# Kernel tuning notes

Measured on AMD Instinct MI355X. Metric: run time of the kernel, lower is better.

Reference implementation:

```python
"""Hybrid diffusion / flow-matching backbone layer over latent tokens.

One trunk layer with two parallel token mixers merged Griffin-style by per-channel
sigmoid gates, followed by a squared-ReLU MLP. Context tokens form an un-noised prefix
processed by the same weights. Context tokens are modulated by c_ctx and read only context.
Latent tokens are modulated by c and read latent plus context tokens.

Inputs:
  x     (BATCH, SEQ, D_MODEL)      noisy latent tokens (flattened grid, GRID_W columns)
  c     (BATCH, D_MODEL)           per-sample conditioning vector
  ctx   (BATCH, CTX_LEN, D_MODEL)  context tokens (no grid, no position)
  c_ctx (D_MODEL,)                 learned constant modulation vector for context tokens
  per-layer parameters stacked along a leading DEPTH axis
Output:
  (BATCH, SEQ, D_MODEL) latent stream after DEPTH layers
"""
import math
import jax, jax.numpy as jnp
from jax import lax

D_MODEL = 2048
BATCH = 4
SEQ = 8192
DEPTH = 1

CTX_LEN = 256
GRID_W = 64

ATTN_HEADS = 8
ATTN_HEAD_DIM = 64
ATTN_VALUE_DIM = 2 * ATTN_HEAD_DIM
ATTN_WIDTH = ATTN_HEADS * ATTN_VALUE_DIM
QK_WIDTH = 2 * ATTN_HEADS * ATTN_HEAD_DIM
ROPE_THETA = 10000.0
Q_BLOCK = 128

POOL_WINDOWS = (2, 4, 8, 16)
POOL_GROUPS = len(POOL_WINDOWS)
POOL_WIDTH = D_MODEL // 2
POOL_GROUP_DIM = POOL_WIDTH // POOL_GROUPS

N_BRANCHES = 2
D_FF = 4 * D_MODEL
EPS = 1e-6

Q_OFF = 0
K_OFF = Q_OFF + QK_WIDTH
V_OFF = K_OFF + QK_WIDTH
P_OFF = V_OFF + ATTN_WIDTH
G_OFF = P_OFF + POOL_WIDTH
IN_WIDTH = G_OFF + N_BRANCHES * D_MODEL


def rmsnorm(x, w):
    xf = x.astype(jnp.float32)
    y = xf * lax.rsqrt(jnp.mean(xf * xf, axis=-1, keepdims=True) + EPS)
    return (y * w.astype(jnp.float32)).astype(x.dtype)


def modulate(x, w, shift, scale):
    return rmsnorm(x, w) * (1 + scale) + shift


def split_qk(t):
    B, L, _ = t.shape
    return t.reshape(B, L, 2 * ATTN_HEADS, ATTN_HEAD_DIM).transpose(0, 2, 1, 3)


def split_v(t):
    B, L, _ = t.shape
    return t.reshape(B, L, ATTN_HEADS, ATTN_VALUE_DIM).transpose(0, 2, 1, 3)


def axial_rope(x, row, col):
    half = x.shape[-1] // 2
    inv_freq = ROPE_THETA ** (-jnp.arange(0, half, 2, dtype=jnp.float32) / half)

    def rot(xa, pos):
        ang = pos.astype(jnp.float32)[:, None] * inv_freq[None, :]
        cos, sin = jnp.cos(ang), jnp.sin(ang)
        x1, x2 = xa[..., : half // 2], xa[..., half // 2:]
        return jnp.concatenate([x1 * cos - x2 * sin, x1 * sin + x2 * cos], axis=-1)

    xf = x.astype(jnp.float32)
    out = jnp.concatenate([rot(xf[..., :half], row), rot(xf[..., half:], col)], axis=-1)
    return out.astype(x.dtype)


def diff_attention(q, k, v, lam):
    B, _, Lq, dh = q.shape
    Lk = k.shape[2]
    nblk = Lq // Q_BLOCK
    qb = q.reshape(B, 2 * ATTN_HEADS, nblk, Q_BLOCK, dh).transpose(2, 0, 1, 3, 4)
    scale = dh ** -0.5

    def block(qi):
        s = jnp.einsum('bhqd,bhkd->bhqk', qi, k, preferred_element_type=jnp.float32) * scale
        p = jax.nn.softmax(s, axis=-1).reshape(B, ATTN_HEADS, 2, Q_BLOCK, Lk)
        a = (p[:, :, 0] - lam * p[:, :, 1]).astype(v.dtype)
        return jnp.einsum('bhqk,bhkd->bqhd', a, v)

    o = lax.map(block, qb)
    return o.transpose(1, 0, 2, 3, 4).reshape(B, Lq, ATTN_HEADS, ATTN_VALUE_DIM)


def multiscale_pool(u, pool_w, pool_scale):
    B, L, _ = u.shape
    uf = u.astype(jnp.float32)
    cs = jnp.pad(jnp.cumsum(uf, axis=1), ((0, 0), (1, 0), (0, 0)))
    t = jnp.arange(L)
    outs = []
    for g, w in enumerate(POOL_WINDOWS):
        sl = slice(g * POOL_GROUP_DIM, (g + 1) * POOL_GROUP_DIM)
        lo = jnp.clip(t - w // 2, 0, L)
        hi = jnp.clip(t + w - w // 2, 0, L)
        csg = cs[..., sl]
        mean = (csg[:, hi] - csg[:, lo]) / (hi - lo).astype(jnp.float32)[None, :, None]
        outs.append(mean - uf[..., sl])
    d = jnp.stack(outs, axis=2).astype(u.dtype)
    y = jnp.einsum('blgc,gcd->blgd', d, pool_w).reshape(B, L, POOL_WIDTH)
    return y * pool_scale


def token_mixer(q, k_all, v_all, pool_in, gate_logits, lam, lam_init, subln_w,
                pool_w, pool_scale, w_a_up, w_b_up, w_o):
    B, L = pool_in.shape[:2]
    heads = diff_attention(q, k_all, v_all, lam)
    heads = rmsnorm(heads, subln_w) * (1.0 - lam_init)
    y_a = heads.reshape(B, L, ATTN_WIDTH) @ w_a_up
    y_b = multiscale_pool(pool_in, pool_w, pool_scale) @ w_b_up
    g = jax.nn.sigmoid(gate_logits.astype(jnp.float32)).astype(y_a.dtype)
    g_a, g_b = g[..., :D_MODEL], g[..., D_MODEL:]
    return (g_a * y_a + g_b * y_b) @ w_o


def sq_relu_mlp(h, w1, w2):
    return jnp.square(jax.nn.relu(h @ w1)) @ w2


def setup_inputs(seed: int = 0) -> dict:
    key = jax.random.key(seed)
    ks = jax.random.split(key, 24)
    f32 = jnp.float32

    def nrm(k, shape, scale):
        return jax.random.normal(k, shape, f32) * scale

    return {
        "x": nrm(ks[0], (BATCH, SEQ, D_MODEL), 1.0),
        "c": nrm(ks[1], (BATCH, D_MODEL), 1.0),
        "ctx": nrm(ks[2], (BATCH, CTX_LEN, D_MODEL), 1.0),
        "c_ctx": nrm(ks[3], (D_MODEL,), 1.0),
        "w_mod": nrm(ks[4], (DEPTH, D_MODEL, 6 * D_MODEL), D_MODEL ** -0.5),
        "b_mod": nrm(ks[5], (DEPTH, 6 * D_MODEL), 0.02),
        "norm_attn_w": 1.0 + nrm(ks[6], (DEPTH, D_MODEL), 0.1),
        "w_in": nrm(ks[7], (DEPTH, D_MODEL, IN_WIDTH), D_MODEL ** -0.5),
        "q_norm_w": 1.0 + nrm(ks[8], (DEPTH, ATTN_HEAD_DIM), 0.1),
        "k_norm_w": 1.0 + nrm(ks[9], (DEPTH, ATTN_HEAD_DIM), 0.1),
        "lambda_q1": nrm(ks[10], (DEPTH, ATTN_HEAD_DIM), 0.1),
        "lambda_k1": nrm(ks[11], (DEPTH, ATTN_HEAD_DIM), 0.1),
        "lambda_q2": nrm(ks[12], (DEPTH, ATTN_HEAD_DIM), 0.1),
        "lambda_k2": nrm(ks[13], (DEPTH, ATTN_HEAD_DIM), 0.1),
        "subln_w": 1.0 + nrm(ks[14], (DEPTH, ATTN_VALUE_DIM), 0.1),
        "pool_w": nrm(ks[15], (DEPTH, POOL_GROUPS, POOL_GROUP_DIM, POOL_GROUP_DIM), POOL_GROUP_DIM ** -0.5),
        "pool_scale": 1.0 + nrm(ks[16], (DEPTH, POOL_WIDTH), 0.1),
        "w_a_up": nrm(ks[17], (DEPTH, ATTN_WIDTH, D_MODEL), ATTN_WIDTH ** -0.5),
        "w_b_up": nrm(ks[18], (DEPTH, POOL_WIDTH, D_MODEL), POOL_WIDTH ** -0.5),
        "w_o": nrm(ks[19], (DEPTH, D_MODEL, D_MODEL), D_MODEL ** -0.5),
        "norm_mlp_w": 1.0 + nrm(ks[20], (DEPTH, D_MODEL), 0.1),
        "w_ff1": nrm(ks[21], (DEPTH, D_MODEL, D_FF), D_MODEL ** -0.5),
        "w_ff2": nrm(ks[22], (DEPTH, D_FF, D_MODEL), D_FF ** -0.5),
    }


def reference(x, c, ctx, c_ctx, w_mod, b_mod, norm_attn_w, w_in, q_norm_w, k_norm_w,
              lambda_q1, lambda_k1, lambda_q2, lambda_k2, subln_w, pool_w, pool_scale,
              w_a_up, w_b_up, w_o, norm_mlp_w, w_ff1, w_ff2):
    L = x.shape[1]
    rows = L // GRID_W
    row = jnp.repeat(jnp.arange(rows), GRID_W)
    col = jnp.tile(jnp.arange(GRID_W), rows)

    x_ctx = ctx
    for l in range(DEPTH):
        last = l == DEPTH - 1
        lam_init = 0.8 - 0.6 * math.exp(-0.3 * l)
        lam = (jnp.exp(jnp.sum(lambda_q1[l].astype(jnp.float32) * lambda_k1[l].astype(jnp.float32)))
               - jnp.exp(jnp.sum(lambda_q2[l].astype(jnp.float32) * lambda_k2[l].astype(jnp.float32)))
               + lam_init)

        mod = (jax.nn.silu(c) @ w_mod[l] + b_mod[l])[:, None, :]
        sa, ca, ga, sm, cm, gm = jnp.split(mod, 6, axis=-1)
        mod_c = jax.nn.silu(c_ctx) @ w_mod[l] + b_mod[l]
        sa_c, ca_c, ga_c, sm_c, cm_c, gm_c = jnp.split(mod_c, 6, axis=-1)

        h_c = modulate(x_ctx, norm_attn_w[l], sa_c, ca_c)
        if last:
            p_c_kv = h_c @ w_in[l][:, K_OFF:P_OFF]
        else:
            p_c = h_c @ w_in[l]
            p_c_kv = p_c[..., K_OFF:P_OFF]
        k_c = rmsnorm(split_qk(p_c_kv[..., :QK_WIDTH]), k_norm_w[l])
        v_c = split_v(p_c_kv[..., QK_WIDTH:])

        h = modulate(x, norm_attn_w[l], sa, ca)
        p = h @ w_in[l]
        q = axial_rope(rmsnorm(split_qk(p[..., Q_OFF:K_OFF]), q_norm_w[l]), row, col)
        k = axial_rope(rmsnorm(split_qk(p[..., K_OFF:V_OFF]), k_norm_w[l]), row, col)
        v = split_v(p[..., V_OFF:P_OFF])
        k_all = jnp.concatenate([k, k_c], axis=2)
        v_all = jnp.concatenate([v, v_c], axis=2)
        mix = token_mixer(q, k_all, v_all, p[..., P_OFF:G_OFF], p[..., G_OFF:], lam, lam_init,
                          subln_w[l], pool_w[l], pool_scale[l], w_a_up[l], w_b_up[l], w_o[l])
        x = x + ga * mix
        x = x + gm * sq_relu_mlp(modulate(x, norm_mlp_w[l], sm, cm), w_ff1[l], w_ff2[l])

        if not last:
            q_c = rmsnorm(split_qk(p_c[..., Q_OFF:K_OFF]), q_norm_w[l])
            mix_c = token_mixer(q_c, k_c, v_c, p_c[..., P_OFF:G_OFF], p_c[..., G_OFF:], lam, lam_init,
                                subln_w[l], pool_w[l], pool_scale[l], w_a_up[l], w_b_up[l], w_o[l])
            x_ctx = x_ctx + ga_c * mix_c
            x_ctx = x_ctx + gm_c * sq_relu_mlp(modulate(x_ctx, norm_mlp_w[l], sm_c, cm_c),
                                               w_ff1[l], w_ff2[l])
    return x
```

## Files before the change

kernel.hip:

```cpp
#include <hip/hip_runtime.h>
#include <hip/hip_cooperative_groups.h>
#include <cstdio>
#include <cstdint>
namespace cg = cooperative_groups;

#ifndef MK_REP_MASK
#define MK_REP_MASK 0
#endif
#ifndef MK_MULTI
#define MK_MULTI 0
#endif

#define LAS __attribute__((address_space(3)))
typedef unsigned short bf16_t;
typedef short bf16x8 __attribute__((ext_vector_type(8)));
typedef short s16x4 __attribute__((ext_vector_type(4)));
typedef float f32x4 __attribute__((ext_vector_type(4)));
typedef float f32x16 __attribute__((ext_vector_type(16)));
typedef unsigned u32x4 __attribute__((ext_vector_type(4)));
typedef unsigned u32x2 __attribute__((ext_vector_type(2)));

constexpr int DM = 2048, NB = 4, SEQ = 8192, CTX = 256, MTOK = NB * SEQ, SKV = SEQ + CTX, MKV = NB * SKV;
constexpr int INW = 8192, DFF = 8192, NMOD = 6 * DM;
constexpr int LDQKV = 3072, LDPG = 5120;
constexpr float EPS = 1e-6f;
constexpr int NPHASE = 10;

constexpr size_t MiB = 1u << 20;
constexpr size_t WS_MOD = 0, WS_ROPE = 256 * 1024, WS_BAR = 512 * 1024;
constexpr size_t WS_WIN = 1 * MiB, WS_WFF1 = 33 * MiB, WS_WFF2 = 65 * MiB, WS_WO = 97 * MiB, WS_WA = 105 * MiB, WS_WB = 109 * MiB, WS_WP = 113 * MiB;
constexpr size_t WS_H = 114 * MiB, WS_HC = 242 * MiB, WS_QKV = 246 * MiB, WS_PG = 444 * MiB, WS_D = 764 * MiB, WS_POOLED = 828 * MiB, WS_OSUB = 892 * MiB;
constexpr size_t WS_HEADS = WS_OSUB + 64 * MiB, WS_X1 = WS_D  , WS_M = WS_H, WS_H2 = WS_OSUB, WS_U = WS_QKV, WS_END = 1020 * MiB;
static_assert(WS_QKV + (size_t)MKV * LDQKV * 2 <= WS_PG && WS_PG + (size_t)MTOK * LDPG * 2 <= WS_D && WS_U + (size_t)MTOK * DFF * 2 <= WS_D, "ws map");

__device__ __forceinline__ unsigned cvt_pk_bf16(float lo, float hi) { unsigned r; asm volatile("v_cvt_pk_bf16_f32 %0, %1, %2" : "=v"(r) : "v"(lo), "v"(hi)); return r; }
__device__ __forceinline__ float bflo(unsigned w) { return __uint_as_float(w << 16); }
__device__ __forceinline__ float bfhi(unsigned w) { return __uint_as_float(w & 0xffff0000u); }
__device__ __forceinline__ float wave_sum(float v) {
#pragma unroll
    for (int o = 1; o < 64; o <<= 1) v += __shfl_xor(v, o);
    return v;
}
__device__ __forceinline__ float sigmoidf_(float v) { return __builtin_amdgcn_rcpf(1.0f + __builtin_amdgcn_exp2f(-1.4426950408889634f * v)); }

__device__ __forceinline__ int lane_id_opaque() { unsigned m = ~0u; asm volatile("" : "+s"(m)); return (int)__builtin_amdgcn_mbcnt_hi(m, __builtin_amdgcn_mbcnt_lo(m, 0u)); }

namespace pg8 {
constexpr int BM = 256, BK = 64, HALF = 128, HTB = HALF * BK * 2, STAGE_BYTES = 8 * HTB, NXCD = 8, WGM = 8;
__host__ __device__ __forceinline__ int lds_byte(int r, int c) { const int st = (r >> 4) * 2 + (c >> 5), rr = r & 15, cc = c & 31, ob = rr * 64 + cc * 2; return st * 1024 + (ob ^ (((ob >> 9) & 1) << 5)); }
__host__ __device__ __forceinline__ void stage_rc(int b, int& R, int& C) { const int st = b / 1024, sb = b % 1024, swz = sb ^ (((sb >> 9) & 1) << 5); R = (st >> 1) * 16 + swz / 64; C = (st & 1) * 32 + (swz % 64) / 2; }
__host__ __device__ __forceinline__ int perm32(int rho) { const int n = rho >> 4, i = rho & 15; return 8 * (i >> 2) + 4 * n + (i & 3); }

struct Unit { int pm, pn; };
struct Gemm { const bf16_t* A; const bf16_t* Bt; int M, N, K, lda, ldb, akoff; size_t ksa, ksb; };

struct StaticOrder {
    int nM, nN, nwg, G, c;
    __device__ void init(int M, int N, int G_, int c_) { nM = M / BM; nN = N / BM; nwg = nM * nN; G = G_; c = c_; }
    __device__ bool next(int i, Unit& u) const {
        const long L = (long)i * G + c; if (L >= nwg) return false;
        int wgid = (int)L; { const int q = nwg / NXCD, r = nwg % NXCD, xcd = wgid % NXCD, off = wgid / NXCD; wgid = (xcd < r ? xcd * (q + 1) : r * (q + 1) + (xcd - r) * q) + off; }
        const int nig = WGM * nN, gid = wgid / nig, fm = gid * WGM, gsz = (nM - fm) < WGM ? (nM - fm) : WGM;
        u.pm = fm + ((wgid % nig) % gsz); u.pn = (wgid % nig) / gsz; return true;
    }
};

enum { E_G1 = 0, E_CTX, E_POOL, E_YA, E_YB, E_WO, E_FF1, E_FF2 };
template <int MODE> struct Epi {
    bf16_t* o16; bf16_t* o16b; float* o32; const float* x32; const float* vec; const bf16_t* g16;
    static __device__ __forceinline__ u32x4 pack8(const f32x4& v0, const f32x4& v1) { u32x4 w; w.x = cvt_pk_bf16(v0[0], v0[1]); w.y = cvt_pk_bf16(v0[2], v0[3]); w.z = cvt_pk_bf16(v1[0], v1[1]); w.w = cvt_pk_bf16(v1[2], v1[3]); return w; }
    static __device__ __forceinline__ void mul8(f32x4& v0, f32x4& v1, const u32x4& g) { v0[0] *= bflo(g.x); v0[1] *= bfhi(g.x); v0[2] *= bflo(g.y); v0[3] *= bfhi(g.y); v1[0] *= bflo(g.z); v1[1] *= bfhi(g.z); v1[2] *= bflo(g.w); v1[3] *= bfhi(g.w); }
    static __device__ __forceinline__ void add8(f32x4& v0, f32x4& v1, const u32x4& a) { v0[0] += bflo(a.x); v0[1] += bfhi(a.x); v0[2] += bflo(a.y); v0[3] += bfhi(a.y); v1[0] += bflo(a.z); v1[1] += bfhi(a.z); v1[2] += bflo(a.w); v1[3] += bfhi(a.w); }
    __device__ __forceinline__ void operator()(const f32x4 (&acc)[2][2][4][2], const Unit& u, int wr, int wc, int fr, int fq) const {
        const int rowt = u.pm * BM + wr * 64 + fr, colt = u.pn * BM + wc * 32 + 8 * fq;
        if constexpr (MODE == E_WO || MODE == E_FF2) {
            const float* gv = vec + (size_t)(rowt >> 13) * NMOD + colt;
            f32x4 g[2][2];
#pragma unroll
            for (int bj = 0; bj < 2; ++bj) { g[bj][0] = *(const f32x4*)(gv + bj * HALF); g[bj][1] = *(const f32x4*)(gv + bj * HALF + 4); }
#pragma unroll
            for (int ai = 0; ai < 2; ++ai) {
                if constexpr (MODE == E_WO) {
                    f32x4 xb[4][2][2];
#pragma unroll
                    for (int m = 0; m < 4; ++m)
#pragma unroll
                        for (int bj = 0; bj < 2; ++bj) { const size_t off = (size_t)(rowt + ai * HALF + m * 16) * DM + colt + bj * HALF;
                            xb[m][bj][0] = __builtin_nontemporal_load((const f32x4*)(x32 + off)); xb[m][bj][1] = __builtin_nontemporal_load((const f32x4*)(x32 + off + 4)); }
#pragma unroll
                    for (int m = 0; m < 4; ++m)
#pragma unroll
                        for (int bj = 0; bj < 2; ++bj) { const size_t off = (size_t)(rowt + ai * HALF + m * 16) * DM + colt + bj * HALF;
                            *(u32x4*)(o16 + off) = pack8(xb[m][bj][0] + g[bj][0] * acc[ai][bj][m][0], xb[m][bj][1] + g[bj][1] * acc[ai][bj][m][1]); }
                } else {
                    u32x4 xb[4][2];
#pragma unroll
                    for (int m = 0; m < 4; ++m)
#pragma unroll
                        for (int bj = 0; bj < 2; ++bj) xb[m][bj] = *(const u32x4*)(g16 + (size_t)(rowt + ai * HALF + m * 16) * DM + colt + bj * HALF);
#pragma unroll
                    for (int m = 0; m < 4; ++m)
#pragma unroll
                        for (int bj = 0; bj < 2; ++bj) { const size_t off = (size_t)(rowt + ai * HALF + m * 16) * DM + colt + bj * HALF;
                            f32x4 v0 = g[bj][0] * acc[ai][bj][m][0], v1 = g[bj][1] * acc[ai][bj][m][1];
                            add8(v0, v1, xb[m][bj]);
                            *(f32x4*)(o32 + off) = v0; *(f32x4*)(o32 + off + 4) = v1; }
                }
            }
        } else if constexpr (MODE == E_YA || MODE == E_YB) {
#pragma unroll
            for (int ai = 0; ai < 2; ++ai) {
                u32x4 gb[4][2], mb[4][2];
#pragma unroll
                for (int m = 0; m < 4; ++m)
#pragma unroll
                    for (int bj = 0; bj < 2; ++bj) { const int row = rowt + ai * HALF + m * 16, col = colt + bj * HALF;
                        gb[m][bj] = *(const u32x4*)(g16 + (size_t)row * LDPG + 1024 + (MODE == E_YB ? DM : 0) + col);
                        if constexpr (MODE == E_YB) mb[m][bj] = *(const u32x4*)(o16 + (size_t)row * DM + col); }
#pragma unroll
                for (int m = 0; m < 4; ++m)
#pragma unroll
                    for (int bj = 0; bj < 2; ++bj) { const int row = rowt + ai * HALF + m * 16, col = colt + bj * HALF;
                        f32x4 v0 = acc[ai][bj][m][0], v1 = acc[ai][bj][m][1];
                        mul8(v0, v1, gb[m][bj]);
                        if constexpr (MODE == E_YB) add8(v0, v1, mb[m][bj]);
                        *(u32x4*)(o16 + (size_t)row * DM + col) = pack8(v0, v1); }
            }
        } else {
#pragma unroll
        for (int ai = 0; ai < 2; ++ai)
#pragma unroll
            for (int m = 0; m < 4; ++m) {
                const int row = rowt + ai * HALF + m * 16;
#pragma unroll
                for (int bj = 0; bj < 2; ++bj) {
                    const int col = colt + bj * HALF;
                    f32x4 v0 = acc[ai][bj][m][0], v1 = acc[ai][bj][m][1];
                    if constexpr (MODE == E_G1) {
                        bf16_t* p;
                        if (u.pn < 12) { p = o16 + (size_t)(row + (row >> 13) * CTX) * LDQKV + col; }
                        else { p = o16b + (size_t)row * LDPG + (col - 3072);
                            if (u.pn >= 16) {
#pragma unroll
                                for (int j = 0; j < 4; ++j) { v0[j] = sigmoidf_(v0[j]); v1[j] = sigmoidf_(v1[j]); } } }
                        *(u32x4*)p = pack8(v0, v1);
                    } else if constexpr (MODE == E_CTX) {
                        *(u32x4*)(o16 + (size_t)(u.pm * SKV + SEQ + (row - u.pm * BM)) * LDQKV + 1024 + col) = pack8(v0, v1);
                    } else if constexpr (MODE == E_POOL) {
                        const f32x4 s0 = *(const f32x4*)(vec + col), s1 = *(const f32x4*)(vec + col + 4);
                        v0 = v0 * s0; v1 = v1 * s1;
                        *(u32x4*)(o16 + (size_t)row * 1024 + col) = pack8(v0, v1);
                    } else if constexpr (MODE == E_FF1) {
#pragma unroll
                        for (int j = 0; j < 4; ++j) { const float a = fmaxf(v0[j], 0.f), b = fmaxf(v1[j], 0.f); v0[j] = a * a; v1[j] = b * b; }
                        __builtin_nontemporal_store(pack8(v0, v1), (u32x4*)(o16 + (size_t)(col >> 6) * ((size_t)MTOK * 64) + (size_t)row * 64 + (col & 63)));
                    }
                }
            }
        }
    }
};

template <class EpiT>
__device__ __forceinline__ void gemm_phase(const int tid, LAS unsigned char* lds, const Gemm g, const StaticOrder& S, const EpiT& E) {
    const int wid = __builtin_amdgcn_readfirstlane(tid >> 6), lane = tid & 63, wr = wid >> 2, wc = wid & 3, fr = lane & 15, fq = lane >> 4;
    const int K = g.K, nt = K / BK;
    unsigned voffA[2], voffB[2];
#pragma unroll
    for (int i = 0; i < 2; ++i) { int R, C; stage_rc(tid * 16 + i * 8192, R, C); const int Rb = (R & ~31) + perm32(R & 31);
        voffA[i] = (unsigned)(R * g.lda + C) * 2u; voffB[i] = (unsigned)(Rb * g.ldb + C) * 2u; }
    const size_t kstepA = g.ksa, kstepB = g.ksb;
    const size_t hstepA = (size_t)HALF * g.lda * 2, hstepB = (size_t)HALF * g.ldb * 2;
    const size_t tstepA = 2 * hstepA, tstepB = 2 * hstepB;
    const unsigned ldsw = (unsigned)wid * 1024u;
    const int aoff = lds_byte(wr * 64 + fr, fq * 8), boff = lds_byte(wc * 32 + fr, fq * 8);
#define PG8_SA(b, h) (((b) * 2 + (h)) * HTB)
#define PG8_SB(b, h) ((4 + (b) * 2 + (h)) * HTB)
#define PG8_STAGE(bufoff, gbase, voff) do { _Pragma("unroll") for (int _i = 0; _i < 2; ++_i) \
        __builtin_amdgcn_global_load_lds((const unsigned*)((const char*)(gbase) + (voff)[_i]), (LAS unsigned*)(lds + (bufoff) + ldsw + _i * 8192), 16, 0, 0); } while (0)
#define PG8_LDA(dst, b, h) do { _Pragma("unroll") for (int m = 0; m < 4; ++m) _Pragma("unroll") for (int k = 0; k < 2; ++k) dst[m][k] = *(const LAS bf16x8*)(lds + PG8_SA(b, h) + aoff + m * 2048 + k * 1024); } while (0)
#define PG8_LDB(dst, b, h) do { _Pragma("unroll") for (int n = 0; n < 2; ++n) _Pragma("unroll") for (int k = 0; k < 2; ++k) dst[n][k] = *(const LAS bf16x8*)(lds + PG8_SB(b, h) + boff + n * 2048 + k * 1024); } while (0)
#define PG8_MMA(ai, bj, At, Bt) do { __builtin_amdgcn_s_setprio(1); _Pragma("unroll") for (int m = 0; m < 4; ++m) _Pragma("unroll") for (int n = 0; n < 2; ++n) _Pragma("unroll") for (int k = 0; k < 2; ++k) \
        acc[ai][bj][m][n] = __builtin_amdgcn_mfma_f32_16x16x32_bf16(Bt[n][k], At[m][k], acc[ai][bj][m][n], 0, 0, 0); __builtin_amdgcn_s_setprio(0); } while (0)
#define PG8_WAIT_V(n) asm volatile("s_waitcnt vmcnt(" #n ")" ::: "memory")
#define PG8_WAIT_L(n) asm volatile("s_waitcnt lgkmcnt(" #n ")" ::: "memory")
#define PG8_BAR __builtin_amdgcn_s_barrier()
#define PG8_SCHED __builtin_amdgcn_sched_barrier(0)
    Unit cur, nxt; int ui = 0;
    if (!S.next(0, cur)) return;
    f32x4 acc[2][2][4][2];
#pragma unroll
    for (int a = 0; a < 2; ++a)
#pragma unroll
        for (int b = 0; b < 2; ++b)
#pragma unroll
            for (int m = 0; m < 4; ++m)
#pragma unroll
                for (int n = 0; n < 2; ++n) acc[a][b][m][n] = (f32x4){0.f, 0.f, 0.f, 0.f};
    bf16x8 At[4][2], B0[2][2], B1[2][2];
    const char* cA = (const char*)g.A + (size_t)cur.pm * tstepA + (size_t)cur.pn * g.akoff * 2; const char* cB = (const char*)g.Bt + (size_t)cur.pn * tstepB;
    PG8_STAGE(PG8_SB(0, 0), cB, voffB); PG8_STAGE(PG8_SB(0, 1), cB + hstepB, voffB); PG8_STAGE(PG8_SA(0, 0), cA, voffA); PG8_STAGE(PG8_SA(0, 1), cA + hstepA, voffA);
    if (wr == 1) PG8_BAR;
    PG8_WAIT_V(2); PG8_BAR;
    PG8_STAGE(PG8_SB(1, 0), cB + kstepB, voffB); PG8_STAGE(PG8_SA(1, 0), cA + kstepA, voffA); PG8_STAGE(PG8_SB(1, 1), cB + hstepB + kstepB, voffB);
    PG8_WAIT_V(6); PG8_BAR;
    for (;;) {
        const bool has_next = S.next(ui + 1, nxt);
        const char* nA = has_next ? (const char*)g.A + (size_t)nxt.pm * tstepA + (size_t)nxt.pn * g.akoff * 2 : cA; const char* nB = has_next ? (const char*)g.Bt + (size_t)nxt.pn * tstepB : cB;
        for (int t = 0; t < nt; t += 2) {
            const bool last = (t == nt - 2);
            const char* a1 = cA + (size_t)(t + 1) * kstepA;
            const char* a2 = last ? nA : cA + (size_t)(t + 2) * kstepA; const char* b2 = last ? nB : cB + (size_t)(t + 2) * kstepB;
            const char* a3 = a2 + kstepA; const char* b3 = b2 + kstepB;
            PG8_LDB(B0, 0, 0); PG8_LDB(B1, 0, 1); PG8_SCHED; PG8_LDA(At, 0, 0); PG8_STAGE(PG8_SA(1, 1), a1 + hstepA, voffA);
            PG8_WAIT_V(8); PG8_WAIT_L(0); PG8_BAR; PG8_MMA(0, 0, At, B0); PG8_MMA(0, 1, At, B1); PG8_BAR; PG8_SCHED;
            PG8_LDA(At, 0, 1); PG8_STAGE(PG8_SB(0, 0), b2, voffB); PG8_STAGE(PG8_SB(0, 1), b2 + hstepB, voffB); PG8_STAGE(PG8_SA(0, 0), a2, voffA);
            PG8_WAIT_V(8); PG8_WAIT_L(0); PG8_BAR; PG8_MMA(1, 0, At, B0); PG8_MMA(1, 1, At, B1); PG8_BAR; PG8_SCHED;
            PG8_LDB(B0, 1, 0); PG8_LDB(B1, 1, 1); PG8_SCHED; PG8_LDA(At, 1, 0); PG8_STAGE(PG8_SA(0, 1), a2 + hstepA, voffA);
            PG8_WAIT_V(8); PG8_WAIT_L(0); PG8_BAR; PG8_MMA(0, 0, At, B0); PG8_MMA(0, 1, At, B1); PG8_BAR; PG8_SCHED;
            PG8_LDA(At, 1, 1); PG8_STAGE(PG8_SB(1, 0), b3, voffB); PG8_STAGE(PG8_SB(1, 1), b3 + hstepB, voffB); PG8_STAGE(PG8_SA(1, 0), a3, voffA);
            PG8_WAIT_V(8); PG8_WAIT_L(0); PG8_BAR; PG8_MMA(1, 0, At, B0); PG8_MMA(1, 1, At, B1); PG8_BAR; PG8_SCHED;
        }
        if (wr == 0) PG8_BAR;
        E(acc, cur, wr, wc, fr, fq);
        if (!has_next) break;
#pragma unroll
        for (int a = 0; a < 2; ++a)
#pragma unroll
            for (int b = 0; b < 2; ++b)
#pragma unroll
                for (int m = 0; m < 4; ++m)
#pragma unroll
                    for (int n = 0; n < 2; ++n) acc[a][b][m][n] = (f32x4){0.f, 0.f, 0.f, 0.f};
        cur = nxt; cA = nA; cB = nB; ++ui;
        if (wr == 1) PG8_BAR;
    }
    PG8_WAIT_V(0);
    PG8_BAR;
#undef PG8_SA
#undef PG8_SB
#undef PG8_STAGE
#undef PG8_LDA
#undef PG8_LDB
#undef PG8_MMA
#undef PG8_WAIT_V
#undef PG8_WAIT_L
#undef PG8_BAR
#undef PG8_SCHED
}
}

namespace att {
constexpr int NW = 8, QBLK = 32, KVBLK = 64;
constexpr float QSCALE = 0.125f * 1.4426950408889634f;
constexpr int SHM_V = KVBLK * 128 * 2, SHM_K = KVBLK * 64 * 2, NBUF = 4;
#define KSWZ64(row, colB) ((row) * 128 + ((colB) ^ ((((row) >> 1) & 7) << 4)))
#define SBAR() __builtin_amdgcn_sched_barrier(0)
__device__ __forceinline__ int crow(int r, int hi) { return (r & 3) + 8 * (r >> 2) + 4 * hi; }
#define PK4(P, BASE, OUT) do { unsigned a0 = cvt_pk_bf16(P[BASE + 0], P[BASE + 1]), a1 = cvt_pk_bf16(P[BASE + 2], P[BASE + 3]);   \
    unsigned b0 = cvt_pk_bf16(P[BASE + 4], P[BASE + 5]), b1 = cvt_pk_bf16(P[BASE + 6], P[BASE + 7]);                              \
    auto r0 = __builtin_amdgcn_permlane32_swap(a0, b0, false, false); auto r1 = __builtin_amdgcn_permlane32_swap(a1, b1, false, false); \
    u32x4 w = {r0[0], r1[0], r0[1], r1[1]}; OUT = *reinterpret_cast<bf16x8*>(&w); } while (0)
__device__ __forceinline__ void partialSM(f32x16& p0, float& l_reg, bf16x8& pa0, bf16x8& pa1) {
#pragma unroll
    for (int r = 0; r < 16; ++r) p0[r] = __builtin_amdgcn_exp2f(p0[r]);
    float ps = 0;
#pragma unroll
    for (int r = 0; r < 16; ++r) ps += p0[r];
    l_reg += ps;
    PK4(p0, 0, pa0); PK4(p0, 8, pa1);
}
__device__ __forceinline__ void finishSM(f32x16& p1, float& l_reg, bf16x8& pa2, bf16x8& pa3) {
#pragma unroll
    for (int r = 0; r < 16; ++r) p1[r] = __builtin_amdgcn_exp2f(p1[r]);
    float ps = 0;
#pragma unroll
    for (int r = 0; r < 16; ++r) ps += p1[r];
    l_reg += ps;
    PK4(p1, 0, pa2); PK4(p1, 8, pa3);
}
#undef PK4
__device__ __forceinline__ void qkt(f32x16& p0, f32x16& p1, const char* Ks, const bf16x8* qr, const f32x16& negm, int r32, int hi) {
#pragma unroll
    for (int d0 = 0; d0 < 4; ++d0) { const int cb = d0 * 32 + hi * 16;
        bf16x8 b0 = *reinterpret_cast<const bf16x8*>(Ks + KSWZ64(r32, cb));
        bf16x8 b1 = *reinterpret_cast<const bf16x8*>(Ks + KSWZ64(32 + r32, cb));
        if (d0 == 0) { p0 = __builtin_amdgcn_mfma_f32_32x32x16_bf16(b0, qr[0], negm, 0, 0, 0); p1 = __builtin_amdgcn_mfma_f32_32x32x16_bf16(b1, qr[0], negm, 0, 0, 0); }
        else { p0 = __builtin_amdgcn_mfma_f32_32x32x16_bf16(b0, qr[d0], p0, 0, 0, 0); p1 = __builtin_amdgcn_mfma_f32_32x32x16_bf16(b1, qr[d0], p1, 0, 0, 0); } }
}
__device__ __forceinline__ int v_st(int k, int c) { const int kk = (k & ~0xC) | ((k & 4) << 1) | ((k & 8) >> 1); return ((kk >> 3) * 4 + (c >> 5)) * 512 + ((kk & 7) * 32 + (c & 31)) * 2; }
__device__ __forceinline__ int v_rd_base(int lane) { return ((lane & 3) << 3) | (((lane >> 2) & 3) << 6) | (((lane >> 4) & 1) << 5) | (((lane >> 5) & 1) << 8); }
constexpr int v_rd_off(int d0, int ks, int half) { return d0 * 512 + ks * 4096 + half * 2048; }
template <int OFF> __device__ __forceinline__ s16x4 tr_read(int vb) {
    s16x4 r; asm volatile("ds_read_b64_tr_b16 %0, %1 offset:%2" : "=&v"(r) : "v"(vb), "i"(OFF) : "memory"); return r;
}
template <int D0> __device__ __forceinline__ void pv_one(f32x16& od, int vb, bf16x8 pa0, bf16x8 pa1, bf16x8 pa2, bf16x8 pa3) {
    const s16x4 l0 = tr_read<v_rd_off(D0, 0, 0)>(vb), h0 = tr_read<v_rd_off(D0, 0, 1)>(vb), l1 = tr_read<v_rd_off(D0, 1, 0)>(vb), h1 = tr_read<v_rd_off(D0, 1, 1)>(vb);
    const s16x4 l2 = tr_read<v_rd_off(D0, 2, 0)>(vb), h2 = tr_read<v_rd_off(D0, 2, 1)>(vb), l3 = tr_read<v_rd_off(D0, 3, 0)>(vb), h3 = tr_read<v_rd_off(D0, 3, 1)>(vb);
    asm volatile("s_waitcnt lgkmcnt(0)" ::: "memory"); SBAR();
#define PK(L, H) (bf16x8){L[0], L[1], L[2], L[3], H[0], H[1], H[2], H[3]}
    od = __builtin_amdgcn_mfma_f32_32x32x16_bf16(pa0, PK(l0, h0), od, 0, 0, 0);
    od = __builtin_amdgcn_mfma_f32_32x32x16_bf16(pa1, PK(l1, h1), od, 0, 0, 0);
    od = __builtin_amdgcn_mfma_f32_32x32x16_bf16(pa2, PK(l2, h2), od, 0, 0, 0);
    od = __builtin_amdgcn_mfma_f32_32x32x16_bf16(pa3, PK(l3, h3), od, 0, 0, 0);
#undef PK
}
__device__ __forceinline__ void pv_d0(f32x16* o, int vb, bf16x8 pa0, bf16x8 pa1, bf16x8 pa2, bf16x8 pa3) {
    pv_one<0>(o[0], vb, pa0, pa1, pa2, pa3); pv_one<1>(o[1], vb, pa0, pa1, pa2, pa3); pv_one<2>(o[2], vb, pa0, pa1, pa2, pa3); pv_one<3>(o[3], vb, pa0, pa1, pa2, pa3);
// ... 333 lines not shown
        { pg8::Gemm g{Hb, Win_t, MTOK, INW, DM, DM, DM, 0, 128, 128}; pg8::StaticOrder S; S.init(MTOK, INW, G, bx);
          pg8::Epi<pg8::E_G1> E{QKV, PG, nullptr, nullptr, nullptr, nullptr};
          pg8::gemm_phase(tid, ldsl, g, S, E); }
        { pg8::Gemm g{HCb, Win_t + (size_t)1024 * DM, NB * CTX, 2048, DM, DM, DM, 0, 128, 128}; pg8::StaticOrder S; S.init(NB * CTX, 2048, G, bx);
          pg8::Epi<pg8::E_CTX> E{QKV, nullptr, nullptr, nullptr, nullptr, nullptr};
          pg8::gemm_phase(tid, ldsl, g, S, E); }
    }
    SEAM(2);
    if (IN(3)) { PH_VARS;
        const float* qnw = A_->in[I_QNW]; const float* knw = A_->in[I_KNW];
        for (int R = gw; R < MKV; R += NGW) {
            const int t = R % SKV; const bool isc = t >= SEQ;
            const int head = lane >> 1, half = lane & 1;
            bf16_t* p = QKV + (size_t)R * LDQKV + head * 64 + half * 32;
            float y[32];
            { u32x4 a = {0u, 0u, 0u, 0u}, b = a, c = a, d = a;
              if (head >= 16) { a = *(const u32x4*)p; b = *(const u32x4*)(p + 8); c = *(const u32x4*)(p + 16); d = *(const u32x4*)(p + 24); }
              const unsigned w[16] = {a.x, a.y, a.z, a.w, b.x, b.y, b.z, b.w, c.x, c.y, c.z, c.w, d.x, d.y, d.z, d.w};
#pragma unroll
              for (int i = 0; i < 16; ++i) { y[2 * i] = bflo(w[i]); y[2 * i + 1] = bfhi(w[i]); } }
            float ss = 0.f;
#pragma unroll
            for (int i = 0; i < 32; ++i) ss += y[i] * y[i];
            ss += __shfl_xor(ss, 1);
            const float rstd = rsqrtf(ss * (1.f / 64.f) + EPS);
            const float* nw = (head < 16 ? qnw : knw) + half * 32;
#pragma unroll
            for (int i = 0; i < 32; ++i) y[i] = y[i] * rstd * nw[i];
            if (!isc) {
                const int pos = half ? (t & 63) : (t >> 6);
                const float* tb = rope + pos * 32;
#pragma unroll
                for (int i = 0; i < 16; ++i) { const float cs = tb[2 * i], sn = tb[2 * i + 1], a = y[i], b = y[i + 16]; y[i] = a * cs - b * sn; y[i + 16] = a * sn + b * cs; }
            }
            if (head >= 16) {
                u32x4 o[4];
#pragma unroll
                for (int q = 0; q < 4; ++q) { o[q].x = cvt_pk_bf16(y[8 * q], y[8 * q + 1]); o[q].y = cvt_pk_bf16(y[8 * q + 2], y[8 * q + 3]); o[q].z = cvt_pk_bf16(y[8 * q + 4], y[8 * q + 5]); o[q].w = cvt_pk_bf16(y[8 * q + 6], y[8 * q + 7]); }
                *(u32x4*)p = o[0]; *(u32x4*)(p + 8) = o[1]; *(u32x4*)(p + 16) = o[2]; *(u32x4*)(p + 24) = o[3];
            }
        }
        for (long it = (long)vcu * 512 + tid; it < (long)MTOK * 128; it += (long)G * 512) {
            const int row = (int)(it >> 7), ch = (int)(it & 127), gq = ch >> 5, w = 2 << gq;
            const int t = row & (SEQ - 1), rb = row - t;
            const int l0 = max(t - w / 2, 0), h0 = min(t + w - w / 2, SEQ);
            float s[8];
#pragma unroll
            for (int i = 0; i < 8; ++i) s[i] = 0.f;
            for (int tt = l0; tt < h0; ++tt) { const u32x4 a = *(const u32x4*)(PG + (size_t)(rb + tt) * LDPG + ch * 8);
                s[0] += bflo(a.x); s[1] += bfhi(a.x); s[2] += bflo(a.y); s[3] += bfhi(a.y); s[4] += bflo(a.z); s[5] += bfhi(a.z); s[6] += bflo(a.w); s[7] += bfhi(a.w); }
            const float inv = 1.0f / (float)(h0 - l0);
            const u32x4 a = *(const u32x4*)(PG + (size_t)row * LDPG + ch * 8);
            u32x4 o; o.x = cvt_pk_bf16(s[0] * inv - bflo(a.x), s[1] * inv - bfhi(a.x)); o.y = cvt_pk_bf16(s[2] * inv - bflo(a.y), s[3] * inv - bfhi(a.y));
            o.z = cvt_pk_bf16(s[4] * inv - bflo(a.z), s[5] * inv - bfhi(a.z)); o.w = cvt_pk_bf16(s[6] * inv - bflo(a.w), s[7] * inv - bfhi(a.w));
            *(u32x4*)(Db + (size_t)row * 1024 + ch * 8) = o;
        }
    }
    SEAM(3);
    if (IN(4)) { PH_VARS;
        { pg8::Gemm g{Db, Wp_t, MTOK, 1024, 256, 1024, 256, 256, 128, 128}; pg8::StaticOrder S; S.init(MTOK, 1024, G, bx);
          pg8::Epi<pg8::E_POOL> E{POOLED, nullptr, nullptr, nullptr, A_->in[I_POOLS], nullptr};
          pg8::gemm_phase(tid, ldsl, g, S, E); }
        __syncthreads();
    }
    if (IN(4)) { PH_VARS;
        float KN; { float w = fabsf(A_->in[I_KNW][lane]);
#pragma unroll
            for (int o = 1; o < 64; o <<= 1) w = fmaxf(w, __shfl_xor(w, o));
            KN = 8.0f * w * 1.01f; }
        const float l1 = wave_sum(A_->in[I_LQ1][lane] * A_->in[I_LK1][lane]), l2 = wave_sum(A_->in[I_LQ2][lane] * A_->in[I_LK2][lane]);
        const float lam_init = 0.2f, lam = __expf(l1) - __expf(l2) + lam_init;
        const float* subln = A_->in[I_SUBLN];
        for (int U = vcu; U < NB * 8 * (SEQ / 256); U += G) {
            const int bh = U >> 5, qb = U & 31, b = bh >> 3, h = bh & 7;
            const bf16_t* base = QKV + (size_t)b * SKV * LDQKV;
            const bf16_t* qp = base + (size_t)qb * 256 * LDQKV + h * 128; const bf16_t* kp = base + 1024 + h * 128; const bf16_t* vp = base + 2048 + h * 128;
            bf16_t* o1 = OSUB + (size_t)(b * SEQ + qb * 256) * 1024 + h * 128; bf16_t* hd = HEADS + (size_t)(b * SEQ + qb * 256) * 1024 + h * 128;
            att::attn_unit<false>(qp, kp, vp, o1, hd, lam, subln, SKV, KN, (char*)lds, ldsl, wave_k, A_->in[I_QNW], rope, qb * 256);
            att::attn_unit<true>(qp + 64, kp + 64, vp, o1, hd, lam, subln, SKV, KN, (char*)lds, ldsl, wave_k, A_->in[I_QNW], rope, qb * 256);
        }
    }
    SEAM(4);
    if (IN(5)) { PH_VARS;
        { pg8::Gemm g{HEADS, Wa_t, MTOK, DM, 1024, 1024, 1024, 0, 128, 128}; pg8::StaticOrder S; S.init(MTOK, DM, G, bx);
          pg8::Epi<pg8::E_YA> E{Mb, nullptr, nullptr, nullptr, nullptr, PG};
          pg8::gemm_phase(tid, ldsl, g, S, E); }
        __syncthreads();
        { pg8::Gemm g{POOLED, Wb_t, MTOK, DM, 1024, 1024, 1024, 0, 128, 128}; pg8::StaticOrder S; S.init(MTOK, DM, G, bx);
          pg8::Epi<pg8::E_YB> E{Mb, nullptr, nullptr, nullptr, nullptr, PG};
          pg8::gemm_phase(tid, ldsl, g, S, E); }
    }
    SEAM(5);
    if (IN(6)) { PH_VARS;
        pg8::Gemm g{Mb, Wo_t, MTOK, DM, DM, DM, DM, 0, 128, 128}; pg8::StaticOrder S; S.init(MTOK, DM, G, bx);
        pg8::Epi<pg8::E_WO> E{X1, nullptr, nullptr, A_->in[I_X], mod + 2 * DM, nullptr};
        pg8::gemm_phase(tid, ldsl, g, S, E);
    }
    SEAM(6);
    if (IN(7)) { PH_VARS; modulate_rows<bf16_t>(X1, MTOK, 16, A_->in[I_NMW], mod, 3 * DM, 4 * DM, SEQ, H2, gw, NGW, lane); }
    SEAM(7);
    if (IN(8)) { PH_VARS;
        pg8::Gemm g{H2, Wff1_t, MTOK, DFF, DM, DM, DM, 0, 128, 128}; pg8::StaticOrder S; S.init(MTOK, DFF, G, bx);
        pg8::Epi<pg8::E_FF1> E{Ub, nullptr, nullptr, nullptr, nullptr, nullptr};
        pg8::gemm_phase(tid, ldsl, g, S, E);
    }
    SEAM(8);
    if (IN(9)) { PH_VARS;
        pg8::Gemm g{Ub, Wff2_t, MTOK, DM, DFF, 64, DFF, 0, (size_t)MTOK * 128, 128};   pg8::StaticOrder S; S.init(MTOK, DM, G, bx);
        pg8::Epi<pg8::E_FF2> E{nullptr, nullptr, A_->out, nullptr, mod + 5 * DM, X1};
        pg8::gemm_phase(tid, ldsl, g, S, E);
    }
#undef IN
#undef SEAM
}

extern "C" void kernel_launch(void* const* d_in, const int* in_sizes, int n_in, void* d_out, int out_size, void* d_ws, size_t ws_size, hipStream_t stream) {
    static int grid = 0;
    if (grid == 0) {
        if (n_in != 23 || in_sizes[0] != MTOK * DM || out_size != MTOK * DM || ws_size < WS_END) {
            fprintf(stderr, "kernel_launch: shape mismatch n_in %d in0 %d out %d ws %zu (need %zu)\n", n_in, n_in > 0 ? in_sizes[0] : -1, out_size, ws_size, (size_t)WS_END); grid = -1; return; }
        int dev = 0, cus = 0, per_cu = 0;
        hipGetDevice(&dev); hipDeviceGetAttribute(&cus, hipDeviceAttributeMultiprocessorCount, dev);
        if (hipFuncSetAttribute((const void*)fwd_kernel, hipFuncAttributeMaxDynamicSharedMemorySize, LDS_BYTES) != hipSuccess) { fprintf(stderr, "kernel_launch: hipFuncSetAttribute failed\n"); grid = -1; return; }
        hipOccupancyMaxActiveBlocksPerMultiprocessor(&per_cu, (const void*)fwd_kernel, 512, LDS_BYTES);
        if (per_cu < 1) { fprintf(stderr, "kernel_launch: occupancy query says %d blocks/CU\n", per_cu); per_cu = 1; }
        (void)hipGetLastError();
        grid = cus;
    }
    if (grid < 0) return;
#if MK_MULTI
    if (hipMemsetAsync((char*)d_ws + WS_BAR, 0, 256, stream) != hipSuccess) { fprintf(stderr, "kernel_launch: memset failed\n"); return; }
#endif
    Args a{};
    for (int i = 0; i < 23; ++i) a.in[i] = (const float*)d_in[i];
    a.out = (float*)d_out; a.ws = (unsigned char*)d_ws;
#if MK_MULTI
    for (int p = 0; p < NPHASE; ++p) for (int rep = 0; rep < 1 + ((MK_REP_MASK >> p) & 1); ++rep) { a.lo = p; a.hi = p + 1; hipLaunchKernelGGL(fwd_kernel, dim3(grid), dim3(512), LDS_BYTES, stream, a); }
#else
    a.lo = 0; a.hi = NPHASE;
    void* kargs[] = {&a};
    hipError_t e = hipLaunchCooperativeKernel((const void*)fwd_kernel, dim3(grid), dim3(512), kargs, LDS_BYTES, stream);
    if (e != hipSuccess) fprintf(stderr, "cooperative launch failed: %s (grid %d)\n", hipGetErrorString(e), grid);
#endif
}
```

Measured before the change: 5.629 ms.

## Fuse gated Wa and Wb up-projection GEMMs into one paired accumulation pass

Phase 5 ran two back-to-back GEMMs. The first wrote its gated result to Mb, and the second re-read Mb to add its own gated result. They now run as one paired schedule: each tile computes the HEADS·Wa part, rescales the accumulator by ga/gb in registers, then accumulates POOLED·Wb on top, and the final epilogue multiplies by gb. This removes the write and read of the intermediate bf16 buffer, one zeroing of the accumulators and a block barrier. In exchange it adds a reciprocal per element, and dividing by the gate value (clamped near zero) can lose precision.

```diff
diff --git a/kernel.hip b/kernel.hip
--- a/kernel.hip
+++ b/kernel.hip
@@ -51,8 +51,8 @@
 __host__ __device__ __forceinline__ void stage_rc(int b, int& R, int& C) { const int st = b / 1024, sb = b % 1024, swz = sb ^ (((sb >> 9) & 1) << 5); R = (st >> 1) * 16 + swz / 64; C = (st & 1) * 32 + (swz % 64) / 2; }
 __host__ __device__ __forceinline__ int perm32(int rho) { const int n = rho >> 4, i = rho & 15; return 8 * (i >> 2) + 4 * n + (i & 3); }
 
-struct Unit { int pm, pn; };
-struct Gemm { const bf16_t* A; const bf16_t* Bt; int M, N, K, lda, ldb, akoff; size_t ksa, ksb; };
+struct Unit { int pm, pn, part; };
+struct Gemm { const bf16_t* A; const bf16_t* Bt; int M, N, K, lda, ldb, akoff; size_t ksa, ksb; const bf16_t* A2; const bf16_t* Bt2; };
 
 struct StaticOrder {
     int nM, nN, nwg, G, c;
@@ -61,15 +61,37 @@
         const long L = (long)i * G + c; if (L >= nwg) return false;
         int wgid = (int)L; { const int q = nwg / NXCD, r = nwg % NXCD, xcd = wgid % NXCD, off = wgid / NXCD; wgid = (xcd < r ? xcd * (q + 1) : r * (q + 1) + (xcd - r) * q) + off; }
         const int nig = WGM * nN, gid = wgid / nig, fm = gid * WGM, gsz = (nM - fm) < WGM ? (nM - fm) : WGM;
-        u.pm = fm + ((wgid % nig) % gsz); u.pn = (wgid % nig) / gsz; return true;
+        u.pm = fm + ((wgid % nig) % gsz); u.pn = (wgid % nig) / gsz; u.part = 0; return true;
     }
 };
 
-enum { E_G1 = 0, E_CTX, E_POOL, E_YA, E_YB, E_WO, E_FF1, E_FF2 };
+struct PairOrder { StaticOrder S; __device__ bool next(int i, Unit& u) const { if (!S.next(i >> 1, u)) return false; u.part = i & 1; return true; } };
+
+enum { E_G1 = 0, E_CTX, E_POOL, E_YA, E_YB, E_WO, E_FF1, E_FF2, E_YAB };
 template <int MODE> struct Epi {
     bf16_t* o16; bf16_t* o16b; float* o32; const float* x32; const float* vec; const bf16_t* g16;
     static __device__ __forceinline__ u32x4 pack8(const f32x4& v0, const f32x4& v1) { u32x4 w; w.x = cvt_pk_bf16(v0[0], v0[1]); w.y = cvt_pk_bf16(v0[2], v0[3]); w.z = cvt_pk_bf16(v1[0], v1[1]); w.w = cvt_pk_bf16(v1[2], v1[3]); return w; }
     static __device__ __forceinline__ void mul8(f32x4& v0, f32x4& v1, const u32x4& g) { v0[0] *= bflo(g.x); v0[1] *= bfhi(g.x); v0[2] *= bflo(g.y); v0[3] *= bfhi(g.y); v1[0] *= bflo(g.z); v1[1] *= bfhi(g.z); v1[2] *= bflo(g.w); v1[3] *= bfhi(g.w); }
+    static constexpr bool PAIRED = (MODE == E_YAB);
+    __device__ __forceinline__ void mid(f32x4 (&acc)[2][2][4][2], const Unit& u, int wr, int wc, int fr, int fq) const {
+        const int rowt = u.pm * BM + wr * 64 + fr, colt = u.pn * BM + wc * 32 + 8 * fq;
+#pragma unroll
+        for (int ai = 0; ai < 2; ++ai) {
+            u32x4 ga[4][2], gb[4][2];
+#pragma unroll
+            for (int m = 0; m < 4; ++m)
+#pragma unroll
+                for (int bj = 0; bj < 2; ++bj) { const bf16_t* gp = g16 + (size_t)(rowt + ai * HALF + m * 16) * LDPG + 1024 + colt + bj * HALF;
+                    ga[m][bj] = *(const u32x4*)gp; gb[m][bj] = *(const u32x4*)(gp + DM); }
+#pragma unroll
+            for (int m = 0; m < 4; ++m)
+#pragma unroll
+                for (int bj = 0; bj < 2; ++bj) { const unsigned wa[4] = {ga[m][bj].x, ga[m][bj].y, ga[m][bj].z, ga[m][bj].w}, wb[4] = {gb[m][bj].x, gb[m][bj].y, gb[m][bj].z, gb[m][bj].w};
+#pragma unroll
+                    for (int j = 0; j < 4; ++j) { const float r0 = bflo(wa[j]) * __builtin_amdgcn_rcpf(fmaxf(bflo(wb[j]), 1.2e-38f)), r1 = bfhi(wa[j]) * __builtin_amdgcn_rcpf(fmaxf(bfhi(wb[j]), 1.2e-38f));
+                        if (j < 2) { acc[ai][bj][m][0][2 * j] *= r0; acc[ai][bj][m][0][2 * j + 1] *= r1; } else { acc[ai][bj][m][1][2 * j - 4] *= r0; acc[ai][bj][m][1][2 * j - 3] *= r1; } } }
+        }
+    }
     static __device__ __forceinline__ void add8(f32x4& v0, f32x4& v1, const u32x4& a) { v0[0] += bflo(a.x); v0[1] += bfhi(a.x); v0[2] += bflo(a.y); v0[3] += bfhi(a.y); v1[0] += bflo(a.z); v1[1] += bfhi(a.z); v1[2] += bflo(a.w); v1[3] += bfhi(a.w); }
     __device__ __forceinline__ void operator()(const f32x4 (&acc)[2][2][4][2], const Unit& u, int wr, int wc, int fr, int fq) const {
         const int rowt = u.pm * BM + wr * 64 + fr, colt = u.pn * BM + wc * 32 + 8 * fq;
@@ -107,7 +129,7 @@
                             *(f32x4*)(o32 + off) = v0; *(f32x4*)(o32 + off + 4) = v1; }
                 }
             }
-        } else if constexpr (MODE == E_YA || MODE == E_YB) {
+        } else if constexpr (MODE == E_YA || MODE == E_YB || MODE == E_YAB) {
 #pragma unroll
             for (int ai = 0; ai < 2; ++ai) {
                 u32x4 gb[4][2], mb[4][2];
@@ -115,7 +137,7 @@
                 for (int m = 0; m < 4; ++m)
 #pragma unroll
                     for (int bj = 0; bj < 2; ++bj) { const int row = rowt + ai * HALF + m * 16, col = colt + bj * HALF;
-                        gb[m][bj] = *(const u32x4*)(g16 + (size_t)row * LDPG + 1024 + (MODE == E_YB ? DM : 0) + col);
+                        gb[m][bj] = *(const u32x4*)(g16 + (size_t)row * LDPG + 1024 + (MODE == E_YA ? 0 : DM) + col);
                         if constexpr (MODE == E_YB) mb[m][bj] = *(const u32x4*)(o16 + (size_t)row * DM + col); }
 #pragma unroll
                 for (int m = 0; m < 4; ++m)
@@ -161,8 +183,8 @@
     }
 };
 
-template <class EpiT>
-__device__ __forceinline__ void gemm_phase(const int tid, LAS unsigned char* lds, const Gemm g, const StaticOrder& S, const EpiT& E) {
+template <class EpiT, class SchedT>
+__device__ __forceinline__ void gemm_phase(const int tid, LAS unsigned char* lds, const Gemm g, const SchedT& S, const EpiT& E) {
     const int wid = __builtin_amdgcn_readfirstlane(tid >> 6), lane = tid & 63, wr = wid >> 2, wc = wid & 3, fr = lane & 15, fq = lane >> 4;
     const int K = g.K, nt = K / BK;
     unsigned voffA[2], voffB[2];
@@ -198,7 +220,7 @@
 #pragma unroll
                 for (int n = 0; n < 2; ++n) acc[a][b][m][n] = (f32x4){0.f, 0.f, 0.f, 0.f};
     bf16x8 At[4][2], B0[2][2], B1[2][2];
-    const char* cA = (const char*)g.A + (size_t)cur.pm * tstepA + (size_t)cur.pn * g.akoff * 2; const char* cB = (const char*)g.Bt + (size_t)cur.pn * tstepB;
+    const char* cA = (const char*)(cur.part ? g.A2 : g.A) + (size_t)cur.pm * tstepA + (size_t)cur.pn * g.akoff * 2; const char* cB = (const char*)(cur.part ? g.Bt2 : g.Bt) + (size_t)cur.pn * tstepB;
     PG8_STAGE(PG8_SB(0, 0), cB, voffB); PG8_STAGE(PG8_SB(0, 1), cB + hstepB, voffB); PG8_STAGE(PG8_SA(0, 0), cA, voffA); PG8_STAGE(PG8_SA(0, 1), cA + hstepA, voffA);
     if (wr == 1) PG8_BAR;
     PG8_WAIT_V(2); PG8_BAR;
@@ -206,7 +228,7 @@
     PG8_WAIT_V(6); PG8_BAR;
     for (;;) {
         const bool has_next = S.next(ui + 1, nxt);
-        const char* nA = has_next ? (const char*)g.A + (size_t)nxt.pm * tstepA + (size_t)nxt.pn * g.akoff * 2 : cA; const char* nB = has_next ? (const char*)g.Bt + (size_t)nxt.pn * tstepB : cB;
+        const char* nA = has_next ? (const char*)(nxt.part ? g.A2 : g.A) + (size_t)nxt.pm * tstepA + (size_t)nxt.pn * g.akoff * 2 : cA; const char* nB = has_next ? (const char*)(nxt.part ? g.Bt2 : g.Bt) + (size_t)nxt.pn * tstepB : cB;
         for (int t = 0; t < nt; t += 2) {
             const bool last = (t == nt - 2);
             const char* a1 = cA + (size_t)(t + 1) * kstepA;
@@ -222,8 +244,10 @@
             PG8_WAIT_V(8); PG8_WAIT_L(0); PG8_BAR; PG8_MMA(1, 0, At, B0); PG8_MMA(1, 1, At, B1); PG8_BAR; PG8_SCHED;
         }
         if (wr == 0) PG8_BAR;
-        E(acc, cur, wr, wc, fr, fq);
+        bool keep = false;
+        if constexpr (EpiT::PAIRED) { if (cur.part == 0) { E.mid(acc, cur, wr, wc, fr, fq); keep = true; } else E(acc, cur, wr, wc, fr, fq); } else E(acc, cur, wr, wc, fr, fq);
         if (!has_next) break;
+        if (!keep)
 #pragma unroll
         for (int a = 0; a < 2; ++a)
 #pragma unroll
@@ -723,13 +747,9 @@
     }
     SEAM(4);
     if (IN(5)) { PH_VARS;
-        { pg8::Gemm g{HEADS, Wa_t, MTOK, DM, 1024, 1024, 1024, 0, 128, 128}; pg8::StaticOrder S; S.init(MTOK, DM, G, bx);
-          pg8::Epi<pg8::E_YA> E{Mb, nullptr, nullptr, nullptr, nullptr, PG};
-          pg8::gemm_phase(tid, ldsl, g, S, E); }
-        __syncthreads();
-        { pg8::Gemm g{POOLED, Wb_t, MTOK, DM, 1024, 1024, 1024, 0, 128, 128}; pg8::StaticOrder S; S.init(MTOK, DM, G, bx);
-          pg8::Epi<pg8::E_YB> E{Mb, nullptr, nullptr, nullptr, nullptr, PG};
-          pg8::gemm_phase(tid, ldsl, g, S, E); }
+        pg8::Gemm g{HEADS, Wa_t, MTOK, DM, 1024, 1024, 1024, 0, 128, 128, POOLED, Wb_t}; pg8::PairOrder S; S.S.init(MTOK, DM, G, bx);
+        pg8::Epi<pg8::E_YAB> E{Mb, nullptr, nullptr, nullptr, nullptr, PG};
+        pg8::gemm_phase(tid, ldsl, g, S, E);
     }
     SEAM(5);
     if (IN(6)) { PH_VARS;
```

Result: no change. 5.547 ms (-1.5%).
